# Kernel optimization log

Hardware: AMD Instinct MI355X
Metric: run time of the kernel (lower is better)

The kernel has to match this reference:

```python
import math
import jax, jax.numpy as jnp
from jax import lax

D_MODEL = 1024
BATCH = 2
SEQ = 16384
DEPTH = 2

N_A_LAYERS = DEPTH // 2
N_B_LAYERS = DEPTH - N_A_LAYERS
MEM_TOKENS = 256
D_FF = 2816
HEAD_DIM = 64
MEM_HEADS = 4
MEM_WIDTH = MEM_HEADS * HEAD_DIM
MLSTM_HEADS = 4
MLSTM_HEAD_DIM = 192
MLSTM_WIDTH = MLSTM_HEADS * MLSTM_HEAD_DIM
MLSTM_CHUNK = 128
CONV_WIDTH = 4
DILATED_GROUPS = ((128, 1), (512, 4), (2048, 16))
HEADS_PER_GROUP = 4
N_DIL_HEADS = HEADS_PER_GROUP * len(DILATED_GROUPS)
DIL_WIDTH = N_DIL_HEADS * HEAD_DIM
A_IN_WIDTH = 4 * MLSTM_WIDTH + 2 * MLSTM_HEADS + MEM_WIDTH
B_IN_WIDTH = DIL_WIDTH + MEM_WIDTH
NUM_BUCKETS = 32
MAX_DISTANCE = 2048
RMS_EPS = 1e-6
NEG_INF = -1e30
ATTN_SCALE = HEAD_DIM ** -0.5


def rms_norm(x, gain):
    xf = x.astype(jnp.float32)
    y = xf * lax.rsqrt(jnp.mean(xf * xf, axis=-1, keepdims=True) + RMS_EPS)
    return (y * gain.astype(jnp.float32)).astype(x.dtype)


def swiglu(h, w_gate, w_up, w_down):
    return (jax.nn.silu(h @ w_gate) * (h @ w_up)) @ w_down


def causal_conv(x, w):
    C = x.shape[-1]
    return lax.conv_general_dilated(x, w[:, None, :].astype(x.dtype), window_strides=(1,),
                                    padding=[(w.shape[0] - 1, 0)],
                                    dimension_numbers=('NWC', 'WIO', 'NWC'),
                                    feature_group_count=C)


def t5_causal_bucket(dist):
    max_exact = NUM_BUCKETS // 2
    d_f = jnp.maximum(dist, 1).astype(jnp.float32)
    large = max_exact + (jnp.log(d_f / max_exact) / math.log(MAX_DISTANCE / max_exact)
                         * (NUM_BUCKETS - max_exact)).astype(jnp.int32)
    large = jnp.minimum(large, NUM_BUCKETS - 1)
    return jnp.where(dist < max_exact, dist, large)


def mlstm_chunkwise(q, k, v, i_pre, f_pre):
    B, S, H, DK = q.shape
    DV = v.shape[-1]
    L = MLSTM_CHUNK
    NC = S // L
    f32 = jnp.float32

    def chunks(t):
        t = t.astype(f32).reshape(B, NC, L, H, *t.shape[3:])
        return jnp.moveaxis(t, 3, 2)

    qc = chunks(q)
    kc = chunks(k) * (DK ** -0.5)
    vc = chunks(v)
    ic = chunks(i_pre)
    logf = jax.nn.log_sigmoid(chunks(f_pre))
    b = jnp.cumsum(logf, axis=-1)
    b_last = b[..., -1]
    a = b_last[..., None] - b + ic

    def step(carry, xs):
        C, n, m = carry
        k_j, v_j, a_j, bl_j = xs
        m_new = jnp.maximum(bl_j + m, jnp.max(a_j, axis=-1))
        w = jnp.exp(a_j - m_new[..., None])
        decay = jnp.exp(bl_j + m - m_new)
        C_new = decay[..., None, None] * C + jnp.einsum('bhl,bhlk,bhlv->bhkv', w, k_j, v_j)
        n_new = decay[..., None] * n + jnp.einsum('bhl,bhlk->bhk', w, k_j)
        return (C_new, n_new, m_new), (C, n, m)

    init = (jnp.zeros((B, H, DK, DV), f32), jnp.zeros((B, H, DK), f32), jnp.zeros((B, H), f32))
    xs = (jnp.moveaxis(kc, 1, 0), jnp.moveaxis(vc, 1, 0), jnp.moveaxis(a, 1, 0), jnp.moveaxis(b_last, 1, 0))
    _, (C0, n0, m0) = lax.scan(step, init, xs)
    C0 = jnp.moveaxis(C0, 0, 1)
    n0 = jnp.moveaxis(n0, 0, 1)
    m0 = jnp.moveaxis(m0, 0, 1)

    causal = jnp.tril(jnp.ones((L, L), dtype=bool))
    Dlog = jnp.where(causal, b[..., :, None] - b[..., None, :] + ic[..., None, :], NEG_INF)
    g = b + m0[..., None]
    m_t = jnp.maximum(g, jnp.max(Dlog, axis=-1))
    W = jnp.exp(Dlog - m_t[..., None]) * jnp.einsum('bchtk,bchsk->bchts', qc, kc)
    inter = jnp.exp(g - m_t)
    num = jnp.einsum('bchts,bchsv->bchtv', W, vc) + inter[..., None] * jnp.einsum('bchtk,bchkv->bchtv', qc, C0)
    den = jnp.sum(W, axis=-1) + inter * jnp.einsum('bchtk,bchk->bcht', qc, n0)
    h = num / jnp.maximum(jnp.abs(den), jnp.exp(-m_t))[..., None]
    return jnp.moveaxis(h, 2, 3).reshape(B, S, H, DV)


def dilated_group_attention(q, k, v, bias_table, window, dilation):
    B, S, H, E = q.shape
    blk = window // dilation
    span = window
    Lp = -(-S // span) * span
    nb = Lp // span
    pad = ((0, 0), (0, Lp - S), (0, 0), (0, 0))

    def to_blocks(t):
        t = jnp.pad(t.astype(jnp.float32), pad).reshape(B, Lp // dilation, dilation, H, E)
        return jnp.transpose(t, (0, 2, 1, 3, 4)).reshape(B, dilation, nb, blk, H, E)

    qb = to_blocks(q)
    kb = to_blocks(k)
    vb = to_blocks(v)
    prev = lambda t: jnp.pad(t, ((0, 0), (0, 0), (1, 0), (0, 0), (0, 0), (0, 0)))[:, :, :-1]
    kk = jnp.concatenate([prev(kb), kb], axis=3)
    vv = jnp.concatenate([prev(vb), vb], axis=3)

    qi = jnp.arange(blk)[:, None]
    kj = jnp.arange(2 * blk)[None, :]
    m_off = qi + blk - kj
    band = (m_off >= 0) & (m_off <= blk)
    bucket = t5_causal_bucket(jnp.clip(m_off, 0, blk) * dilation)
    bias = jnp.transpose(bias_table.astype(jnp.float32)[bucket], (2, 0, 1))
    n_idx = jnp.arange(nb)[:, None, None]
    allowed = band[None] & ~((n_idx == 0) & (kj[None] < blk))

    s = jnp.einsum('brnqhe,brnkhe->brnhqk', qb, kk) * ATTN_SCALE + bias
    s = jnp.where(allowed[:, None], s, NEG_INF)
    mx = jnp.max(s, axis=-1, keepdims=True)
    p = jnp.exp(s - mx)
    den = jnp.sum(p, axis=-1)
    out = jnp.einsum('brnhqk,brnkhe->brnqhe', p, vv) / jnp.moveaxis(den, 3, 4)[..., None]
    lse = mx[..., 0] + jnp.log(den)

    out = jnp.transpose(out.reshape(B, dilation, Lp // dilation, H, E), (0, 2, 1, 3, 4)).reshape(B, Lp, H, E)[:, :S]
    lse = jnp.moveaxis(lse, 3, 4).reshape(B, dilation, Lp // dilation, H)
    lse = jnp.transpose(lse, (0, 2, 1, 3)).reshape(B, Lp, H)[:, :S]
    return out, lse


def memory_cross_attention(q_mem, mem_n, w_mem_kv, q_gain, k_gain):
    B, S, _ = q_mem.shape
    M = mem_n.shape[1]
    q = rms_norm(q_mem.reshape(B, S, MEM_HEADS, HEAD_DIM), q_gain)
    kv = mem_n @ w_mem_kv
    k = rms_norm(kv[..., :MEM_WIDTH].reshape(B, M, MEM_HEADS, HEAD_DIM), k_gain)
    v = kv[..., MEM_WIDTH:].reshape(B, M, MEM_HEADS, HEAD_DIM)
    s = jnp.einsum('bshe,bmhe->bhsm', q.astype(jnp.float32), k.astype(jnp.float32)) * ATTN_SCALE
    p = jax.nn.softmax(s, axis=-1)
    out = jnp.einsum('bhsm,bmhe->bshe', p, v.astype(jnp.float32))
    return out.reshape(B, S, MEM_WIDTH).astype(q_mem.dtype)


def mlstm_mixer(h, mem_n, w_in, conv_w, gate_bias, h_gain, w_out, w_mem_kv, mq_gain, mk_gain):
    B, S, _ = h.shape
    W = MLSTM_WIDTH
    p = h @ w_in
    qk = jax.nn.silu(causal_conv(p[..., :2 * W], conv_w))
    v = p[..., 2 * W:3 * W]
    o = p[..., 3 * W:4 * W]
    gates = p[..., 4 * W:4 * W + 2 * MLSTM_HEADS].astype(jnp.float32) + gate_bias.astype(jnp.float32)
    q_mem = p[..., 4 * W + 2 * MLSTM_HEADS:]
    heads = lambda t: t.reshape(B, S, MLSTM_HEADS, MLSTM_HEAD_DIM)
    cell = mlstm_chunkwise(heads(qk[..., :W]), heads(qk[..., W:]), heads(v),
                           gates[..., :MLSTM_HEADS], gates[..., MLSTM_HEADS:])
    cell = rms_norm(cell, h_gain).reshape(B, S, W)
    h_a = (jax.nn.sigmoid(o.astype(jnp.float32)) * cell).astype(h.dtype)
    h_m = memory_cross_attention(q_mem, mem_n, w_mem_kv, mq_gain, mk_gain)
    return jnp.concatenate([h_a, h_m], axis=-1) @ w_out


def dilated_mixer(h, mem_n, k_sh, v_sh, w_q, q_gain, w_out, rel_bias, w_mem_kv, mq_gain, mk_gain):
    B, S, _ = h.shape
    p = h @ w_q
    q_d = rms_norm(p[..., :DIL_WIDTH].reshape(B, S, len(DILATED_GROUPS), HEADS_PER_GROUP, HEAD_DIM), q_gain)
    outs, lses = [], []
    for g, (window, dilation) in enumerate(DILATED_GROUPS):
        table = rel_bias[:, g * HEADS_PER_GROUP:(g + 1) * HEADS_PER_GROUP]
        o_g, l_g = dilated_group_attention(q_d[:, :, g], k_sh[:, :, g], v_sh[:, :, g], table, window, dilation)
        outs.append(o_g)
        lses.append(l_g)
    outs = jnp.stack(outs, axis=2)
    alpha = jax.nn.softmax(jnp.stack(lses, axis=2), axis=2)
    h_d = (outs * alpha[..., None]).reshape(B, S, DIL_WIDTH).astype(h.dtype)
    h_m = memory_cross_attention(p[..., DIL_WIDTH:], mem_n, w_mem_kv, mq_gain, mk_gain)
    return jnp.concatenate([h_d, h_m], axis=-1) @ w_out


def setup_inputs(seed: int = 0) -> dict:
    key = jax.random.key(seed)
    ks = iter(jax.random.split(key, 40))
    nrm = lambda shape, scale: jax.random.normal(next(ks), shape, jnp.float32) * scale
    gain = lambda shape: 1.0 + nrm(shape, 0.02)
    D, F = D_MODEL, D_FF
    return {
        'x': nrm((BATCH, SEQ, D), 1.0),
        'mem': nrm((BATCH, MEM_TOKENS, D), 1.0),
        'ffn1_norm': gain((DEPTH, D)),
        'ffn1_w_gate': nrm((DEPTH, D, F), D ** -0.5),
        'ffn1_w_up': nrm((DEPTH, D, F), D ** -0.5),
        'ffn1_w_down': nrm((DEPTH, F, D), F ** -0.5),
        'ffn2_norm': gain((DEPTH, D)),
        'ffn2_w_gate': nrm((DEPTH, D, F), D ** -0.5),
        'ffn2_w_up': nrm((DEPTH, D, F), D ** -0.5),
        'ffn2_w_down': nrm((DEPTH, F, D), F ** -0.5),
        'mix_norm': gain((DEPTH, D)),
        'mem_norm': gain((DEPTH, D)),
        'w_mem_kv': nrm((DEPTH, D, 2 * MEM_WIDTH), D ** -0.5),
        'mem_q_norm': gain((DEPTH, HEAD_DIM)),
        'mem_k_norm': gain((DEPTH, HEAD_DIM)),
        'a_w_in': nrm((N_A_LAYERS, D, A_IN_WIDTH), D ** -0.5),
        'a_conv': nrm((N_A_LAYERS, CONV_WIDTH, 2 * MLSTM_WIDTH), CONV_WIDTH ** -0.5),
        'a_gate_bias': jnp.concatenate([nrm((N_A_LAYERS, MLSTM_HEADS), 0.1),
                                        3.0 + nrm((N_A_LAYERS, MLSTM_HEADS), 0.5)], axis=-1),
        'a_h_norm': gain((N_A_LAYERS, MLSTM_HEADS, MLSTM_HEAD_DIM)),
        'a_w_out': nrm((N_A_LAYERS, MLSTM_WIDTH + MEM_WIDTH, D), (MLSTM_WIDTH + MEM_WIDTH) ** -0.5),
        'b_w_q': nrm((N_B_LAYERS, D, B_IN_WIDTH), D ** -0.5),
        'b_q_norm': gain((N_B_LAYERS, HEAD_DIM)),
        'b_w_out': nrm((N_B_LAYERS, DIL_WIDTH + MEM_WIDTH, D), (DIL_WIDTH + MEM_WIDTH) ** -0.5),
        'kv_norm': gain((D,)),
        'w_kv': nrm((D, 2 * DIL_WIDTH), D ** -0.5),
        'kv_k_norm': gain((HEAD_DIM,)),
        'rel_bias': nrm((NUM_BUCKETS, N_DIL_HEADS), 0.3),
    }


def reference(x, mem, ffn1_norm, ffn1_w_gate, ffn1_w_up, ffn1_w_down,
              ffn2_norm, ffn2_w_gate, ffn2_w_up, ffn2_w_down,
              mix_norm, mem_norm, w_mem_kv, mem_q_norm, mem_k_norm,
              a_w_in, a_conv, a_gate_bias, a_h_norm, a_w_out,
              b_w_q, b_q_norm, b_w_out, kv_norm, w_kv, kv_k_norm, rel_bias):
    B, S, _ = x.shape
    n_groups = len(DILATED_GROUPS)
    k_sh = None
    v_sh = None
    for layer in range(DEPTH):
        x = x + 0.5 * swiglu(rms_norm(x, ffn1_norm[layer]), ffn1_w_gate[layer], ffn1_w_up[layer], ffn1_w_down[layer])
        h = rms_norm(x, mix_norm[layer])
        mem_n = rms_norm(mem, mem_norm[layer])
# ... rest of the reference not shown
```

## Files before the change

kernel.hip:

```cpp
#include <hip/hip_runtime.h>
#include <hip/hip_cooperative_groups.h>
#include <stdint.h>
#include <stdio.h>
namespace cg = cooperative_groups;

typedef unsigned short bf16_t;
typedef __attribute__((ext_vector_type(8))) short bf16x8;
typedef __attribute__((ext_vector_type(4))) float f32x4;
#define LAS __attribute__((address_space(3)))
#define VMWAIT() asm volatile("s_waitcnt vmcnt(0)" ::: "memory")

constexpr int kT = 32768, kS = 16384;
constexpr int NTHR = 512, NWAVE = 8;
constexpr float EPS = 1e-6f;

constexpr size_t GU_SZ = 5632ull * 1024, DN_SZ = 1024ull * 2816, KV_SZ = 1536ull * 1024, IN_SZ = 3584ull * 1024,
                 SQ_SZ = 1024ull * 1024, MKV_SZ = 512ull * 1024;
constexpr size_t W_GU0 = 0, W_GU1 = GU_SZ, W_GU2 = 2 * GU_SZ, W_KV = 3 * GU_SZ, W_GU3 = W_KV + KV_SZ,
                 W_DN0 = W_GU3 + GU_SZ, W_DN1 = W_DN0 + DN_SZ, W_DN2 = W_DN1 + DN_SZ, W_DN3 = W_DN2 + DN_SZ,
                 W_IN = W_DN3 + DN_SZ, W_AOUT = W_IN + IN_SZ, W_BQ = W_AOUT + SQ_SZ, W_BOUT = W_BQ + SQ_SZ,
                 W_MKV0 = W_BOUT + SQ_SZ, W_MKV1 = W_MKV0 + MKV_SZ, W_END = W_MKV1 + MKV_SZ;
constexpr size_t PSZ = (size_t)kT * 768 * 2;
constexpr size_t OFF_W = 0;
constexpr size_t OFF_XB = (W_END * 2 + 255) / 256 * 256;
constexpr size_t OFF_R1 = OFF_XB + (size_t)kT * 1024 * 2;
constexpr size_t OFF_R2 = OFF_R1 + 4 * PSZ;
constexpr size_t OFF_CAT = OFF_R2 + 2 * PSZ;
constexpr size_t OFF_SSQ = OFF_CAT + (size_t)kT * 1024 * 2;
constexpr size_t OFF_G = OFF_SSQ + (size_t)kT * 16 * 4;
constexpr size_t OFF_MEMB = OFF_G + (size_t)kT * 8 * 4;
constexpr size_t OFF_SSQM = OFF_MEMB + 512ull * 1024 * 2;
constexpr size_t OFF_KMEM = OFF_SSQM + 512ull * 16 * 4;
constexpr size_t OFF_VMEM = OFF_KMEM + 2ull * 512 * 256 * 2;
constexpr size_t OFF_U = OFF_VMEM + 2ull * 512 * 256 * 2;
constexpr size_t OFF_BC = OFF_U + 1024ull * 128 * 4;
constexpr size_t OFF_EW = OFF_BC + 1024ull * 128 * 4;
constexpr size_t OFF_UMAX = OFF_EW + 1024ull * 128 * 2;
constexpr size_t OFF_BL = OFF_UMAX + 4096;
constexpr size_t OFF_M0 = OFF_BL + 4096;
constexpr size_t OFF_BAR = OFF_M0 + 4096;
constexpr size_t OFF_VTOK = OFF_BAR + 16384;
constexpr size_t OFF_DC = OFF_VTOK + 2ull * 512 * 256 * 2;
constexpr size_t OFF_CS = OFF_DC + 4096;
constexpr size_t OFF_END = OFF_CS + 8ull * 208 * 192 * 2;

struct Params {
  const float *x, *mem, *ffn1_norm, *ffn1_wg, *ffn1_wu, *ffn1_wd, *ffn2_norm, *ffn2_wg, *ffn2_wu, *ffn2_wd, *mix_norm,
      *mem_norm, *w_mem_kv, *mem_q_norm, *mem_k_norm, *a_w_in, *a_conv, *a_gate_bias, *a_h_norm, *a_w_out, *b_w_q,
      *b_q_norm, *b_w_out, *kv_norm, *w_kv, *kv_k_norm, *rel_bias;
  float* out;
  char* ws;
};

__shared__ __attribute__((aligned(16))) char smem[146432];

__device__ __forceinline__ bf16_t f2bf(float f) {
  uint32_t u = __float_as_uint(f);
  u += 0x7fffu + ((u >> 16) & 1u);
  return (bf16_t)(u >> 16);
}
__device__ __forceinline__ float bf2f(bf16_t h) { return __uint_as_float(((uint32_t)h) << 16); }
__device__ __forceinline__ float bflo(uint32_t u) { return __uint_as_float(u << 16); }
__device__ __forceinline__ float bfhi(uint32_t u) { return __uint_as_float(u & 0xffff0000u); }
__device__ __forceinline__ uint32_t pack2(float a, float b) { uint32_t r; asm("v_cvt_pk_bf16_f32 %0, %1, %2" : "=v"(r) : "v"(a), "v"(b)); return r; }
__device__ __forceinline__ float dot8(uint4 a, uint4 b) {
  return bflo(a.x) * bflo(b.x) + bfhi(a.x) * bfhi(b.x) + bflo(a.y) * bflo(b.y) + bfhi(a.y) * bfhi(b.y) +
         bflo(a.z) * bflo(b.z) + bfhi(a.z) * bfhi(b.z) + bflo(a.w) * bflo(b.w) + bfhi(a.w) * bfhi(b.w);
}
__device__ __forceinline__ float wave_sum(float v) {
  for (int o = 32; o > 0; o >>= 1) v += __shfl_xor(v, o);
  return v;
}
__device__ __forceinline__ float wave_max(float v) {
  for (int o = 32; o > 0; o >>= 1) v = fmaxf(v, __shfl_xor(v, o));
  return v;
}
__device__ __forceinline__ float dpp_ror_(float v, int) { return v; }
#define DPP_ROR_ADD(v, ctrl) v += __builtin_bit_cast(float, __builtin_amdgcn_update_dpp(0, __builtin_bit_cast(int, v), ctrl, 0xf, 0xf, false))
__device__ __forceinline__ float sum16(float v) {
  DPP_ROR_ADD(v, 0x128); DPP_ROR_ADD(v, 0x124); DPP_ROR_ADD(v, 0x122); DPP_ROR_ADD(v, 0x121);
  return v;
}
#define DPP_ROR_MAX(v, ctrl) v = fmaxf(v, __builtin_bit_cast(float, __builtin_amdgcn_update_dpp(0, __builtin_bit_cast(int, v), ctrl, 0xf, 0xf, false)))
__device__ __forceinline__ float max16(float v) {
  DPP_ROR_MAX(v, 0x128); DPP_ROR_MAX(v, 0x124); DPP_ROR_MAX(v, 0x122); DPP_ROR_MAX(v, 0x121);
  return v;
}
__device__ __forceinline__ float sigmoidf_(float x) { return __builtin_amdgcn_rcpf(1.f + __expf(-x)); }

struct WJob { size_t dst; int Nd, K; };
__device__ __forceinline__ WJob wjob(int j) {
  switch (j) {
    case 0: return {W_GU0, 5632, 1024};
    case 1: return {W_GU1, 5632, 1024};
    case 2: return {W_GU2, 5632, 1024};
    case 3: return {W_GU3, 5632, 1024};
    case 4: return {W_DN0, 1024, 2816};
    case 5: return {W_DN1, 1024, 2816};
    case 6: return {W_DN2, 1024, 2816};
    case 7: return {W_DN3, 1024, 2816};
    case 8: return {W_IN, 3584, 1024};
    case 9: return {W_AOUT, 1024, 1024};
    case 10: return {W_BQ, 1024, 1024};
    case 11: return {W_BOUT, 1024, 1024};
    case 12: return {W_KV, 1536, 1024};
    case 13: return {W_MKV0, 512, 1024};
    default: return {W_MKV1, 512, 1024};
  }
}
__device__ __forceinline__ int headmap(int r256) { const int bj = r256 >> 7, hh = (r256 & 127) >> 5, i = r256 & 31; return hh * 64 + bj * 32 + i; }
__device__ __forceinline__ void wsrc(const Params& P, int j, int n, const float*& p, int& ld, const float*& gain) {
  p = nullptr; ld = 0; gain = nullptr;
  if (j < 4) {
    int layer = j >> 1, which = j & 1;
    int pn = n >> 8, r = n & 255, bj = r >> 7, col = pn * 128 + (r & 127);
    const float* wg = which ? P.ffn2_wg : P.ffn1_wg;
    const float* wu = which ? P.ffn2_wu : P.ffn1_wu;
    p = (bj ? wu : wg) + (size_t)layer * 1024 * 2816 + col;
    ld = 2816;
    gain = (which ? P.ffn2_norm : P.ffn1_norm) + layer * 1024;
  } else if (j < 8) {
    int i = j - 4, layer = i >> 1, which = i & 1;
    p = (which ? P.ffn2_wd : P.ffn1_wd) + (size_t)layer * 2816 * 1024 + n;
    ld = 1024;
  } else if (j == 8) {
    int col = -1;
    if (n < 3072) col = n; else if (n < 3328) col = 3080 + headmap(n - 3072); else if (n < 3336) col = 3072 + (n - 3328);
    if (col >= 0) { p = P.a_w_in + col; ld = 3336; }
    gain = P.mix_norm;
  } else if (j == 9) { p = P.a_w_out + n; ld = 1024; }
  else if (j == 10) { p = P.b_w_q + (n & ~255) + headmap(n & 255); ld = 1024; gain = P.mix_norm + 1024; }
  else if (j == 11) { p = P.b_w_out + n; ld = 1024; }
  else if (j == 12) { int col = (n < 768) ? ((n & ~255) + headmap(n & 255)) : n; p = P.w_kv + col; ld = 1536; gain = P.kv_norm; }
  else { int l = j - 13; int col = (n < 256) ? headmap(n) : n; p = P.w_mem_kv + (size_t)l * 1024 * 512 + col; ld = 512; gain = P.mem_norm + l * 1024; }
}

__device__ __forceinline__ void wave_convert(const Params& P, int widx, int nwv, bool early) {
  bf16_t* W = (bf16_t*)(P.ws + OFF_W);
  const int lane = threadIdx.x & 63;
  int base = 0;
  for (int j = 0; j < 15; ++j) {
    const bool is_early = (j == 0 || j == 4 || j == 8 || j >= 13);
    if (is_early != early) continue;
    WJob wj = wjob(j);
    const int tk_cnt = wj.K >> 6, ntile = (wj.Nd >> 6) * tk_cnt;
    const int first = (widx + nwv - (base % nwv)) % nwv;
    for (int t = first; t < ntile; t += nwv) {
      const int tn = t / tk_cnt, tk = t - tn * tk_cnt, n = (tn << 6) + lane, k0 = tk << 6;
      const float* sp; int ld; const float* gain;
      wsrc(P, j, n, sp, ld, gain);
      float v[64];
#pragma unroll
      for (int k = 0; k < 64; ++k) v[k] = sp ? sp[(size_t)(k0 + k) * ld] : 0.f;
      if (gain) {
#pragma unroll
        for (int k4 = 0; k4 < 16; ++k4) {
          const float4 g4 = *(const float4*)(gain + k0 + k4 * 4);
          v[k4 * 4 + 0] *= g4.x; v[k4 * 4 + 1] *= g4.y; v[k4 * 4 + 2] *= g4.z; v[k4 * 4 + 3] *= g4.w;
        }
      }
      VMWAIT();
      bf16_t* dst = W + wj.dst + (size_t)n * wj.K + k0;
#pragma unroll
      for (int k8 = 0; k8 < 8; ++k8) {
        uint4 o;
        o.x = pack2(v[k8 * 8 + 0], v[k8 * 8 + 1]); o.y = pack2(v[k8 * 8 + 2], v[k8 * 8 + 3]);
        o.z = pack2(v[k8 * 8 + 4], v[k8 * 8 + 5]); o.w = pack2(v[k8 * 8 + 6], v[k8 * 8 + 7]);
        *(uint4*)(dst + k8 * 8) = o;
      }
    }
    base += ntile;
  }
}

__device__ __forceinline__ void phase_convert(const Params& P) {
  bf16_t* W = (bf16_t*)(P.ws + OFF_W);
  float* sT = (float*)smem;
  const int tid = threadIdx.x;
  wave_convert(P, (int)(blockIdx.x * NWAVE + (threadIdx.x >> 6)), (int)(gridDim.x * NWAVE), true);
  bf16_t* xb = (bf16_t*)(P.ws + OFF_XB);
  float* ssq = (float*)(P.ws + OFF_SSQ);
  bf16_t* memb = (bf16_t*)(P.ws + OFF_MEMB);
  float* ssqm = (float*)(P.ws + OFF_SSQM);
  const int lane = tid & 63, gw = blockIdx.x * NWAVE + (tid >> 6), nw = gridDim.x * NWAVE;
  for (int row = gw; row < kT + 512; row += nw) {
    const float* src = (row < kT) ? (P.x + (size_t)row * 1024) : (P.mem + (size_t)(row - kT) * 1024);
    bf16_t* dst = (row < kT) ? (xb + (size_t)row * 1024) : (memb + (size_t)(row - kT) * 1024);
    float* sq = (row < kT) ? (ssq + (size_t)row * 16) : (ssqm + (size_t)(row - kT) * 16);
    float ss = 0.f;
#pragma unroll
    for (int i = 0; i < 4; ++i) {
      float4 v = ((const float4*)src)[lane + 64 * i];
      ss += v.x * v.x + v.y * v.y + v.z * v.z + v.w * v.w;
      uint2 o; o.x = pack2(v.x, v.y); o.y = pack2(v.z, v.w);
      ((uint2*)dst)[lane + 64 * i] = o;
    }
    ss = wave_sum(ss);
    if (lane < 16) sq[lane] = (lane == 0) ? ss : 0.f;
  }
}

constexpr int G8_BM = 256, G8_BK = 64, G8_HALF = 128, G8_HTB = G8_HALF * G8_BK * 2, G8_NXCD = 8, G8_WGM = 8;
__device__ __forceinline__ int lds_byte(int r, int c) { const int st = (r >> 4) * 2 + (c >> 5), rr = r & 15, cc = c & 31, ob = rr * 64 + cc * 2; return st * 1024 + (ob ^ (((ob >> 9) & 1) << 5)); }
__device__ __forceinline__ void stage_rc(int b, int& R, int& C) { const int st = b / 1024, sb = b % 1024, swz = sb ^ (((sb >> 9) & 1) << 5); R = (st >> 1) * 16 + swz / 64; C = (st & 1) * 32 + (swz % 64) / 2; }
__device__ __forceinline__ int perm32(int rho) { const int n = rho >> 4, i = rho & 15; return 8 * (i >> 2) + 4 * n + (i & 3); }
struct Unit { int pm, pn; };
struct StaticOrder {
  int nM, nN, nwg, G, c;
  __device__ void init(int M, int N, int G_, int c_) { nM = M / G8_BM; nN = N / G8_BM; nwg = nM * nN; G = G_; c = c_; }
  __device__ bool next(int i, Unit& u) const {
    const long L = (long)i * G + c; if (L >= nwg) return false;
    int wgid = (int)L; { const int q = nwg / G8_NXCD, r = nwg % G8_NXCD, xcd = wgid % G8_NXCD, off = wgid / G8_NXCD; wgid = (xcd < r ? xcd * (q + 1) : r * (q + 1) + (xcd - r) * q) + off; }
    const int nig = G8_WGM * nN, gid = wgid / nig, fm = gid * G8_WGM, gsz = (nM - fm) < G8_WGM ? (nM - fm) : G8_WGM;
    u.pm = fm + ((wgid % nig) % gsz); u.pn = (wgid % nig) / gsz; return true;
  }
};

__device__ __forceinline__ float rstd_row(const float* ssq, size_t row) {
  const float4* q = (const float4*)(ssq + row * 16);
  float4 a = q[0], b = q[1], c = q[2], d = q[3];
  float s = ((a.x + a.y) + (a.z + a.w)) + ((b.x + b.y) + (b.z + b.w)) + ((c.x + c.y) + (c.z + c.w)) + ((d.x + d.y) + (d.z + d.w));
  return rsqrtf(s * (1.f / 1024.f) + EPS);
}
template <class Epi>
// ... 375 lines not shown
        if (spos - 3 + j >= 0) xv[j] = *(const uint4*)(src - (ptrdiff_t)(3 - j) * 768);
        const float4* wp = (const float4*)(P.a_conv + j * 1536 + 768 + h * 192 + ch);
        w0[j] = wp[0]; w1[j] = wp[1];
      }
      VMWAIT();
      float a[8] = {0.f, 0.f, 0.f, 0.f, 0.f, 0.f, 0.f, 0.f};
#pragma unroll
      for (int j = 0; j < 4; ++j) {
        a[0] += w0[j].x * bflo(xv[j].x); a[1] += w0[j].y * bfhi(xv[j].x); a[2] += w0[j].z * bflo(xv[j].y); a[3] += w0[j].w * bfhi(xv[j].y);
        a[4] += w1[j].x * bflo(xv[j].z); a[5] += w1[j].y * bfhi(xv[j].z); a[6] += w1[j].z * bflo(xv[j].w); a[7] += w1[j].w * bfhi(xv[j].w);
      }
#pragma unroll
      for (int e = 0; e < 8; ++e) a[e] = a[e] / (1.f + __expf(-a[e])) * kscale;
      uint4 o; o.x = pack2(a[0], a[1]); o.y = pack2(a[2], a[3]); o.z = pack2(a[4], a[5]); o.w = pack2(a[6], a[7]);
      *(uint4*)(kc + (tok0 + t) * 768 + h * 192 + ch) = o;
      *(uint4*)(sX + t * 200 + ch) = o;
    }
    __syncthreads();
    for (int it = tid; it < 192 * 16; it += NTHR) {
      const int k = it >> 4, lg = it & 15;
      uint4 o;
      o.x = (uint32_t)sX[(lg * 8 + 0) * 200 + k] | ((uint32_t)sX[(lg * 8 + 1) * 200 + k] << 16);
      o.y = (uint32_t)sX[(lg * 8 + 2) * 200 + k] | ((uint32_t)sX[(lg * 8 + 3) * 200 + k] << 16);
      o.z = (uint32_t)sX[(lg * 8 + 4) * 200 + k] | ((uint32_t)sX[(lg * 8 + 5) * 200 + k] << 16);
      o.w = (uint32_t)sX[(lg * 8 + 6) * 200 + k] | ((uint32_t)sX[(lg * 8 + 7) * 200 + k] << 16);
      *(uint4*)(kTt + ((size_t)item * 192 + k) * 128 + lg * 8) = o;
    }
    __syncthreads();
    for (int it = tid; it < 128 * 24; it += NTHR) {
      const int t = it / 24, ch = (it - t * 24) * 8;
      uint4 v = *(const uint4*)(Pv + (tok0 + t) * 768 + h * 192 + ch);
      *(uint4*)(sX + t * 200 + ch) = v;
    }
    __syncthreads();
    for (int it = tid; it < 192 * 16; it += NTHR) {
      const int k = it >> 4, lg = it & 15;
      uint4 o;
      o.x = (uint32_t)sX[(lg * 8 + 0) * 200 + k] | ((uint32_t)sX[(lg * 8 + 1) * 200 + k] << 16);
      o.y = (uint32_t)sX[(lg * 8 + 2) * 200 + k] | ((uint32_t)sX[(lg * 8 + 3) * 200 + k] << 16);
      o.z = (uint32_t)sX[(lg * 8 + 4) * 200 + k] | ((uint32_t)sX[(lg * 8 + 5) * 200 + k] << 16);
      o.w = (uint32_t)sX[(lg * 8 + 6) * 200 + k] | ((uint32_t)sX[(lg * 8 + 7) * 200 + k] << 16);
      *(uint4*)(VT + ((size_t)item * 192 + k) * 128 + lg * 8) = o;
    }
  }
}

__device__ __forceinline__ void phase_scan(const Params& P) {
  const bf16_t* kTt = (const bf16_t*)(P.ws + OFF_R2);
  const bf16_t* VT = kTt + (size_t)kT * 768;
  const bf16_t* eW = (const bf16_t*)(P.ws + OFF_EW);
  const float* umaxA = (const float*)(P.ws + OFF_UMAX);
  const float* blA = (const float*)(P.ws + OFF_BL);
  float* m0A = (float*)(P.ws + OFF_M0);
  float* DcA = (float*)(P.ws + OFF_DC);
  bf16_t* CS = (bf16_t*)(P.ws + OFF_CS);
  bf16_t* C0T = (bf16_t*)(P.ws + OFF_R1) + (size_t)kT * 768;
  const int lane = threadIdx.x & 63, wid = threadIdx.x >> 6, nw = gridDim.x * NWAVE;
  const int r = lane & 15, q = lane >> 4;
  for (int unit = wid * gridDim.x + blockIdx.x; unit < 832; unit += nw) {
    const int sc2 = unit / 416, u2 = unit - sc2 * 416, ca = sc2 * 64;
    const int bh = u2 / 52, rem = u2 - bh * 52, mv = rem >> 2, nk = rem & 3;
    const bf16_t* vt_base = VT + ((size_t)bh * 128 * 192 + (mv < 12 ? mv : 0) * 16 + r) * 128 + q * 8;
    const bf16_t* kt_base = kTt + ((size_t)bh * 128 * 192 + nk * 48 + r) * 128 + q * 8;
    const bf16_t* ew_base = eW + (size_t)bh * 128 * 128 + q * 8;
    bf16_t* c0_base = C0T + ((size_t)bh * 128 * 208 + mv * 16 + q * 4) * 192 + nk * 48 + r;
    f32x4 acc[3];
#pragma unroll
    for (int n = 0; n < 3; ++n) acc[n] = (f32x4){0.f, 0.f, 0.f, 0.f};
    float m = 0.f;
    for (int i = 0; i < ca; ++i) { const float bli = blA[bh * 128 + i], umi = umaxA[bh * 128 + i]; m = fmaxf(bli + m, bli + umi); }
    const float m_a = m;
    float dsum = 0.f;
    uint4 A[4], B[3][4], E[4];
    float bl, um;
#define SCAN_LOAD(A_, B_, E_, bl_, um_, cc)                                                            \
  do {                                                                                                 \
    _Pragma("unroll") for (int ks = 0; ks < 4; ++ks) {                                                 \
      A_[ks] = *(const uint4*)(vt_base + (size_t)(cc) * 192 * 128 + ks * 32);                          \
      E_[ks] = *(const uint4*)(ew_base + (size_t)(cc) * 128 + ks * 32);                                \
      _Pragma("unroll") for (int n = 0; n < 3; ++n)                                                    \
        B_[n][ks] = *(const uint4*)(kt_base + (size_t)(cc) * 192 * 128 + (size_t)n * 16 * 128 + ks * 32); \
    }                                                                                                  \
    bl_ = blA[bh * 128 + (cc)]; um_ = umaxA[bh * 128 + (cc)];                                          \
  } while (0)
    SCAN_LOAD(A, B, E, bl, um, ca);
    VMWAIT();
    for (int c = ca; c < ca + 64; ++c) {
#pragma unroll
      for (int n = 0; n < 3; ++n)
#pragma unroll
        for (int j = 0; j < 4; ++j) c0_base[(size_t)c * 208 * 192 + j * 192 + n * 16] = f2bf(acc[n][j]);
      if (rem == 0 && lane == 0) { m0A[bh * 128 + c] = m; DcA[bh * 128 + c] = sc2 ? __expf(dsum + m_a - m) : 0.f; }
      uint4 nA[4], nB[3][4], nE[4];
      float nbl = 0.f, num = 0.f;
      const int cn = (c + 1 < ca + 64) ? c + 1 : c;
      SCAN_LOAD(nA, nB, nE, nbl, num, cn);
      const float mn = fmaxf(bl + m, bl + um);
      const float decay = __expf(bl + m - mn), sc = __expf(um + bl - mn);
      m = mn;
      dsum += bl;
      f32x4 U[3];
#pragma unroll
      for (int n = 0; n < 3; ++n) U[n] = (f32x4){0.f, 0.f, 0.f, 0.f};
#pragma unroll
      for (int ks = 0; ks < 4; ++ks) {
        uint4 af;
        if (mv < 12) af = mul_bf16x8(A[ks], E[ks]);
        else af = (r == 0) ? E[ks] : make_uint4(0u, 0u, 0u, 0u);
#pragma unroll
        for (int n = 0; n < 3; ++n)
          U[n] = __builtin_amdgcn_mfma_f32_16x16x32_bf16(u4_to_frag(af), u4_to_frag(B[n][ks]), U[n], 0, 0, 0);
      }
#pragma unroll
      for (int n = 0; n < 3; ++n)
#pragma unroll
        for (int j = 0; j < 4; ++j) acc[n][j] = acc[n][j] * decay + sc * U[n][j];
      VMWAIT();
#pragma unroll
      for (int ks = 0; ks < 4; ++ks) {
        A[ks] = nA[ks]; E[ks] = nE[ks];
#pragma unroll
        for (int n = 0; n < 3; ++n) B[n][ks] = nB[n][ks];
      }
      bl = nbl; um = num;
    }
    if (sc2 == 0) {
      bf16_t* cs_base = CS + ((size_t)bh * 208 + mv * 16 + q * 4) * 192 + nk * 48 + r;
#pragma unroll
      for (int n = 0; n < 3; ++n)
#pragma unroll
        for (int j = 0; j < 4; ++j) cs_base[j * 192 + n * 16] = f2bf(acc[n][j]);
    }
#undef SCAN_LOAD
  }
}

__device__ __forceinline__ void phase_chunk(const Params& P) {
  const bf16_t* Pq = (const bf16_t*)(P.ws + OFF_R1);
  const bf16_t* Po = Pq + (size_t)3 * kT * 768;
  const bf16_t* C0T = Pq + (size_t)kT * 768;
  const bf16_t* kc = (const bf16_t*)(P.ws + OFF_XB);
  const bf16_t* VT = (const bf16_t*)(P.ws + OFF_R2) + (size_t)kT * 768;
  const float* uArr = (const float*)(P.ws + OFF_U);
  const float* bArr = (const float*)(P.ws + OFF_BC);
  const float* m0A = (const float*)(P.ws + OFF_M0);
  const float* DcA = (const float*)(P.ws + OFF_DC);
  const bf16_t* CS = (const bf16_t*)(P.ws + OFF_CS);
  bf16_t* Cat = (bf16_t*)(P.ws + OFF_CAT);
  bf16_t* sQ = (bf16_t*)smem;
  float* sU = (float*)(smem + 51200);
  float* sMx = (float*)(smem + 51712);
  float* sBt = (float*)(smem + 52224);
  float* sCw = (float*)(smem + 52736);
  const int tid = threadIdx.x, lane = tid & 63, wid = tid >> 6, r = lane & 15, q = lane >> 4;
  bf16_t* sWw = (bf16_t*)(smem + 55808) + wid * (16 * 136);
  for (int item = blockIdx.x; item < 1024; item += gridDim.x) {
    const int bh = item >> 7, c = item & 127, b = bh >> 2, h = bh & 3;
    const size_t tok0 = (size_t)b * kS + (size_t)c * 128;
    __syncthreads();
    for (int i = tid; i < 768; i += NTHR) { int j = i / 192, ch = i - j * 192; sCw[i] = P.a_conv[j * 1536 + h * 192 + ch]; }
    if (tid < 128) { sU[tid] = uArr[(size_t)item * 128 + tid]; sBt[tid] = bArr[(size_t)item * 128 + tid]; }
    const float m0 = m0A[item];
    __syncthreads();
    if (tid < 128) {
      float mx = m0;
      for (int s2 = 0; s2 <= tid; ++s2) mx = fmaxf(mx, sU[s2]);
      sMx[tid] = mx;
    }
    for (int it = tid; it < 128 * 24; it += NTHR) {
      const int t = it / 24, ch = (it - t * 24) * 8;
      const int spos = c * 128 + t;
      const bf16_t* src = Pq + (tok0 + t) * 768 + h * 192 + ch;
      float a[8] = {0.f, 0.f, 0.f, 0.f, 0.f, 0.f, 0.f, 0.f};
#pragma unroll
      for (int j = 0; j < 4; ++j) {
        uint4 xv = make_uint4(0u, 0u, 0u, 0u);
        if (spos - 3 + j >= 0) xv = *(const uint4*)(src - (ptrdiff_t)(3 - j) * 768);
        const float* w = sCw + j * 192 + ch;
        a[0] += w[0] * bflo(xv.x); a[1] += w[1] * bfhi(xv.x); a[2] += w[2] * bflo(xv.y); a[3] += w[3] * bfhi(xv.y);
        a[4] += w[4] * bflo(xv.z); a[5] += w[5] * bfhi(xv.z); a[6] += w[6] * bflo(xv.w); a[7] += w[7] * bfhi(xv.w);
      }
#pragma unroll
      for (int e = 0; e < 8; ++e) a[e] = a[e] / (1.f + __expf(-a[e]));
      uint4 o; o.x = pack2(a[0], a[1]); o.y = pack2(a[2], a[3]); o.z = pack2(a[4], a[5]); o.w = pack2(a[6], a[7]);
      *(uint4*)(sQ + t * 200 + ch) = o;
    }
    __syncthreads();
    {
      const int t0 = wid * 16, nmax = t0 >> 4, ks2max = (t0 + 15) >> 5;
      {
        bf16x8 Qf[6];
#pragma unroll
        for (int ks = 0; ks < 6; ++ks) Qf[ks] = *(const bf16x8*)(sQ + (t0 + r) * 200 + ks * 32 + q * 8);
        float mxr[4];
#pragma unroll
        for (int j = 0; j < 4; ++j) mxr[j] = sMx[t0 + q * 4 + j];
#pragma unroll
        for (int n = 0; n < 8; ++n) {
          f32x4 sa = (f32x4){0.f, 0.f, 0.f, 0.f};
          if (n <= nmax) {
            uint4 Kf[6];
#pragma unroll
            for (int ks = 0; ks < 6; ++ks) Kf[ks] = *(const uint4*)(kc + (tok0 + n * 16 + r) * 768 + h * 192 + ks * 32 + q * 8);
#pragma unroll
            for (int ks = 0; ks < 6; ++ks) sa = __builtin_amdgcn_mfma_f32_16x16x32_bf16(Qf[ks], u4_to_frag(Kf[ks]), sa, 0, 0, 0);
          }
          const int scol = n * 16 + r;
          const float us = sU[scol];
#pragma unroll
          for (int j = 0; j < 4; ++j) {
            const int trow = t0 + q * 4 + j;
            float w = (n <= nmax && scol <= trow) ? __expf(us - mxr[j]) * sa[j] : 0.f;
            sWw[(q * 4 + j) * 136 + scol] = f2bf(w);
          }
        }
      }
      f32x4 acc[13];
#pragma unroll
      for (int nv = 0; nv < 13; ++nv) acc[nv] = (f32x4){0.f, 0.f, 0.f, 0.f};
      if (c >= 64) {
#pragma unroll 1
        for (int ks = 0; ks < 6; ++ks) {
          const bf16x8 qf = *(const bf16x8*)(sQ + (t0 + r) * 200 + ks * 32 + q * 8);
          uint4 Bf[13];
#pragma unroll
          for (int nv = 0; nv < 13; ++nv) Bf[nv] = *(const uint4*)(CS + ((size_t)bh * 208 + nv * 16 + r) * 192 + ks * 32 + q * 8);
#pragma unroll
          for (int nv = 0; nv < 13; ++nv) acc[nv] = __builtin_amdgcn_mfma_f32_16x16x32_bf16(qf, u4_to_frag(Bf[nv]), acc[nv], 0, 0, 0);
        }
        const float Dc = DcA[item];
#pragma unroll
        for (int nv = 0; nv < 13; ++nv) acc[nv] = acc[nv] * Dc;
      }
#pragma unroll 1
      for (int ks = 0; ks < 6; ++ks) {
        const bf16x8 qf = *(const bf16x8*)(sQ + (t0 + r) * 200 + ks * 32 + q * 8);
        uint4 Bf[13];
#pragma unroll
        for (int nv = 0; nv < 13; ++nv) Bf[nv] = *(const uint4*)(C0T + ((size_t)item * 208 + nv * 16 + r) * 192 + ks * 32 + q * 8);
#pragma unroll
        for (int nv = 0; nv < 13; ++nv) acc[nv] = __builtin_amdgcn_mfma_f32_16x16x32_bf16(qf, u4_to_frag(Bf[nv]), acc[nv], 0, 0, 0);
      }
#pragma unroll
      for (int j = 0; j < 4; ++j) {
        const float inter = __expf(m0 - sMx[t0 + q * 4 + j]);
#pragma unroll
        for (int nv = 0; nv < 13; ++nv) acc[nv][j] *= inter;
      }
#pragma unroll 1
      for (int ks2 = 0; ks2 <= ks2max; ++ks2) {
        const bf16x8 wf = *(const bf16x8*)(sWw + r * 136 + ks2 * 32 + q * 8);
        uint4 Bf[12];
#pragma unroll
        for (int nv = 0; nv < 12; ++nv) Bf[nv] = *(const uint4*)(VT + ((size_t)item * 192 + nv * 16 + r) * 128 + ks2 * 32 + q * 8);
#pragma unroll
        for (int nv = 0; nv < 12; ++nv) acc[nv] = __builtin_amdgcn_mfma_f32_16x16x32_bf16(wf, u4_to_frag(Bf[nv]), acc[nv], 0, 0, 0);
        const uint32_t one2 = (r == 0) ? 0x3F803F80u : 0u;
        acc[12] = __builtin_amdgcn_mfma_f32_16x16x32_bf16(wf, u4_to_frag(make_uint4(one2, one2, one2, one2)), acc[12], 0, 0, 0);
      }
      float hg[12];
#pragma unroll
      for (int nv = 0; nv < 12; ++nv) hg[nv] = P.a_h_norm[h * 192 + nv * 16 + r];
#pragma unroll 1
      for (int j = 0; j < 4; ++j) {
        const int trow = t0 + q * 4 + j;
        const size_t tok = tok0 + trow;
        float og[12];
#pragma unroll
        for (int nv = 0; nv < 12; ++nv) og[nv] = bf2f(Po[tok * 768 + h * 192 + nv * 16 + r]);
        float accj[13];
#pragma unroll
        for (int nv = 0; nv < 13; ++nv) accj[nv] = (j == 0) ? acc[nv][0] : (j == 1) ? acc[nv][1] : (j == 2) ? acc[nv][2] : acc[nv][3];
        const float den = __shfl(accj[12], lane & 48);
        const float mt = sBt[trow] + sMx[trow];
        const float inv = 1.f / fmaxf(fabsf(den), __expf(-mt));
        float ss = 0.f;
#pragma unroll
        for (int nv = 0; nv < 12; ++nv) { accj[nv] *= inv; ss += accj[nv] * accj[nv]; }
        ss = sum16(ss);
        const float rstd = rsqrtf(ss * (1.f / 192.f) + EPS);
        VMWAIT();
#pragma unroll
        for (int nv = 0; nv < 12; ++nv)
          Cat[tok * 1024 + h * 192 + nv * 16 + r] = f2bf(accj[nv] * rstd * hg[nv] * sigmoidf_(og[nv]));
      }
    }
// ... 251 lines not shown
#define ONLY_PHASE -1
#endif
#ifndef SKIP12
#define SKIP12 0
#endif
#ifndef SKIP14
#define SKIP14 0
#endif
#define PH(n) (ONLY_PHASE < 0 || ONLY_PHASE == (n))

__device__ __forceinline__ char* launder(char* p) { asm volatile("" : "+s"(p)); return p; }
__global__ void __launch_bounds__(512, 2) fwd_megakernel(Params P, int pb, int pe) {
#define W ((bf16_t*)(wsl + OFF_W))
#define xb ((bf16_t*)(wsl + OFF_XB))
#define H ((bf16_t*)(wsl + OFF_R1))
#define Pbase ((bf16_t*)(wsl + OFF_R1))
#define Ksh ((bf16_t*)(wsl + OFF_R2))
#define Vsh (Ksh + (size_t)kT * 768)
#define Cat ((bf16_t*)(wsl + OFF_CAT))
#define ssq ((float*)(wsl + OFF_SSQ))
#define G ((float*)(wsl + OFF_G))
#define memb ((bf16_t*)(wsl + OFF_MEMB))
#define ssqm ((float*)(wsl + OFF_SSQM))
#define Kmem ((bf16_t*)(wsl + OFF_KMEM))
#define Vmem ((bf16_t*)(wsl + OFF_VMEM))
  if (pe < -12345) cg::this_grid().sync();
  volatile LAS unsigned* xst_ = (volatile LAS unsigned*)(smem + 131072);
  if (threadIdx.x == 0) { xst_[0] = 0u; xst_[1] = 0u; }
  __syncthreads();
  XcdBarrier xbar_;
  xbar_.bar = (unsigned*)(P.ws + OFF_BAR); xbar_.x = 0; xbar_.st = xst_;
  if (pe - pb > 1) xbar_ = xcd_barrier_post((unsigned*)(P.ws + OFF_BAR), xst_);
  if (pb == 100) {
    char* wsl = P.ws;
    for (size_t i = (size_t)blockIdx.x * NTHR + threadIdx.x; i < (size_t)kT * 1024; i += (size_t)gridDim.x * NTHR) P.out[i] = bf2f(Cat[i]);
    return;
  }
  {
    if (pb <= 0 && 0 < pe && PH(0)) { char* wsl = launder(P.ws); Params Q = P; Q.ws = wsl; (void)Q; phase_convert(Q); }
    if (pb <= 0 && 0 + 1 < pe) grid_barrier();
    if (pb <= 1 && 1 < pe && PH(1)) { char* wsl = launder(P.ws); Params Q = P; Q.ws = wsl; (void)Q; gemm8(xb, W + W_GU0, kT, 5632, 1024, Epi8Swiglu{ssq, H}); }
    if (pb <= 1 && 1 + 1 < pe) grid_barrier();
    if (pb <= 2 && 2 < pe && PH(2)) { char* wsl = launder(P.ws); Params Q = P; Q.ws = wsl; (void)Q; { gemm8(H, W + W_DN0, kT, 1024, 2816, Epi8Resid{P.x, P.out, xb, ssq, 0.5f});
      gemm8(memb, W + W_MKV0, 512, 512, 1024, Epi8MemKv{ssqm, Kmem, (bf16_t*)(wsl + OFF_VTOK), P.mem_k_norm}, 64);
      gemm8(memb, W + W_MKV1, 512, 512, 1024, Epi8MemKv{ssqm, Kmem + 512 * 256, (bf16_t*)(wsl + OFF_VTOK) + 512 * 256, P.mem_k_norm + 64}, 192);
    } }
    if (pb <= 2 && 2 + 1 < pe) grid_barrier();
    if (pb <= 3 && 3 < pe && PH(3)) { char* wsl = launder(P.ws); Params Q = P; Q.ws = wsl; (void)Q; {
      gemm8(xb, W + W_IN, kT, 3584, 1024, Epi8InProj{ssq, Pbase, Cat, G, P.mem_q_norm, P.a_gate_bias});
    } }
    if (pb <= 3 && 3 + 1 < pe) grid_barrier();
    if (pb <= 4 && 4 < pe && PH(4)) { char* wsl = launder(P.ws); Params Q = P; Q.ws = wsl; (void)Q; { memv_transpose((const bf16_t*)(wsl + OFF_VTOK), Vmem); phase_prep(Q); } }
    if (pb <= 4 && 4 + 1 < pe) grid_barrier();
    if (pb <= 5 && 5 < pe && PH(5)) { char* wsl = launder(P.ws); Params Q = P; Q.ws = wsl; (void)Q; phase_scan(Q); { const int wv = (int)(threadIdx.x >> 6) * (int)gridDim.x + (int)blockIdx.x, tot = (int)gridDim.x * NWAVE; if (tot > 832 + 64) { memattn_mfma(Q, 0, wv - 832, tot - 832); if (wv >= 832) wave_convert(Q, wv - 832, tot - 832, false); } else { memattn_mfma(Q, 0, wv, tot); wave_convert(Q, wv, tot, false); } } }
    if (pb <= 5 && 5 + 1 < pe) grid_barrier();
    if (pb <= 6 && 6 < pe && PH(6)) { char* wsl = launder(P.ws); Params Q = P; Q.ws = wsl; (void)Q; phase_chunk(Q); }
    if (pb <= 6 && 6 + 1 < pe) grid_barrier();
    if (pb <= 7 && 7 < pe && PH(7)) { char* wsl = launder(P.ws); Params Q = P; Q.ws = wsl; (void)Q; gemm8(Cat, W + W_AOUT, kT, 1024, 1024, Epi8Resid{P.out, P.out, xb, ssq, 1.f}); }
    if (pb <= 7 && 7 + 1 < pe) grid_barrier();
    if (pb <= 8 && 8 < pe && PH(8)) { char* wsl = launder(P.ws); Params Q = P; Q.ws = wsl; (void)Q; gemm8(xb, W + W_GU1, kT, 5632, 1024, Epi8Swiglu{ssq, H}); }
    if (pb <= 8 && 8 + 1 < pe) grid_barrier();
    if (pb <= 9 && 9 < pe && PH(9)) { char* wsl = launder(P.ws); Params Q = P; Q.ws = wsl; (void)Q; gemm8(H, W + W_DN1, kT, 1024, 2816, Epi8Resid{P.out, P.out, xb, ssq, 0.5f}); }
    if (pb <= 9 && 9 + 1 < pe) grid_barrier();
    if (pb <= 10 && 10 < pe && PH(10)) { char* wsl = launder(P.ws); Params Q = P; Q.ws = wsl; (void)Q; gemm8(xb, W + W_GU2, kT, 7168, 1024, Epi8KvFfn{ssq, H, Ksh, Cat, P.kv_k_norm}); }
    if (pb <= 10 && 10 + 1 < pe) grid_barrier();
    if (pb <= 11 && 11 < pe && PH(11)) { char* wsl = launder(P.ws); Params Q = P; Q.ws = wsl; (void)Q; { gemm8(H, W + W_DN2, kT, 1024, 2816, Epi8Resid{P.out, P.out, xb, ssq, 0.5f}); phase_vtranspose(Cat, Vsh); } }
    if (pb <= 11 && 11 + 1 < pe) grid_barrier();
    if (pb <= 12 && 12 < pe && PH(12) && !SKIP12) { char* wsl = launder(P.ws); Params Q = P; Q.ws = wsl; (void)Q; gemm8(xb, W + W_BQ, kT, 1024, 1024, Epi8QProj{ssq, Cat, P.b_q_norm, P.mem_q_norm + 64}); }
    if (pb <= 12 && 12 + 1 < pe) grid_barrier();
    if (pb <= 13 && 13 < pe && PH(13)) { char* wsl = launder(P.ws); Params Q = P; Q.ws = wsl; (void)Q; { phase_dilated_mfma(Q); memattn_mfma(Q, 1, (int)blockIdx.x * NWAVE + (int)(threadIdx.x >> 6), (int)gridDim.x * NWAVE); } }
    if (pb <= 13 && 13 + 1 < pe) grid_barrier();
    if (pb <= 14 && 14 < pe && PH(14) && !SKIP14) { char* wsl = launder(P.ws); Params Q = P; Q.ws = wsl; (void)Q; gemm8(Cat, W + W_BOUT, kT, 1024, 1024, Epi8Resid{P.out, P.out, xb, ssq, 1.f}); }
    if (pb <= 14 && 14 + 1 < pe) grid_barrier();
    if (pb <= 15 && 15 < pe && PH(15)) { char* wsl = launder(P.ws); Params Q = P; Q.ws = wsl; (void)Q; gemm8(xb, W + W_GU3, kT, 5632, 1024, Epi8Swiglu{ssq, H}); }
    if (pb <= 15 && 15 + 1 < pe) grid_barrier();
    if (pb <= 16 && 16 < pe && PH(16)) { char* wsl = launder(P.ws); Params Q = P; Q.ws = wsl; (void)Q; gemm8(H, W + W_DN3, kT, 1024, 2816, Epi8Resid{P.out, P.out, nullptr, ssq, 0.5f}); }
  }
}
#undef W
#undef xb
#undef H
#undef Pbase
#undef Ksh
#undef Vsh
#undef Cat
#undef ssq
#undef G
#undef memb
#undef ssqm
#undef Kmem
#undef Vmem

extern "C" void kernel_launch(void* const* d_in, const int* in_sizes, int n_in, void* d_out, int out_size, void* d_ws,
                              size_t ws_size, hipStream_t stream) {
  (void)in_sizes; (void)n_in; (void)out_size;
  static int grid_blocks = 0;
  if (!grid_blocks) {
    int dev = 0, cus = 0, per_cu = 0;
    hipGetDevice(&dev);
    hipDeviceGetAttribute(&cus, hipDeviceAttributeMultiprocessorCount, dev);
    hipOccupancyMaxActiveBlocksPerMultiprocessor(&per_cu, fwd_megakernel, NTHR, 0);
    if (per_cu > 1) per_cu = 1;
    grid_blocks = cus * per_cu;
    if (ws_size < OFF_END) fprintf(stderr, "workspace too small: %zu < %zu\n", ws_size, (size_t)OFF_END);
  }
  Params p{};
  const float** pf = (const float**)&p;
// ... 21 lines not shown
```

Before: 3.942 ms.

## Drop split scan with carry-state fixup; add atomic work queue for weight conversion

Replaces the two-way split mLSTM inter-chunk scan (832 units with carry state CS/Dc and a correction GEMM in the chunk phase) with a single sequential 128-step scan over 416 units. This removes the extra carry MFMA work, the Dc and CS buffers, and the serial prefix-decay loop, but it doubles the serial scan length per wave. The late weight conversion now draws tiles from an atomic counter work queue, so waves that finish early pick up more tiles for load balance. The counter is placed in the barrier region and is not visibly reset, so it must start at zero on each launch.

```diff
diff --git a/kernel.hip b/kernel.hip
--- a/kernel.hip
+++ b/kernel.hip
@@ -40,9 +40,7 @@
 constexpr size_t OFF_M0 = OFF_BL + 4096;
 constexpr size_t OFF_BAR = OFF_M0 + 4096;
 constexpr size_t OFF_VTOK = OFF_BAR + 16384;
-constexpr size_t OFF_DC = OFF_VTOK + 2ull * 512 * 256 * 2;
-constexpr size_t OFF_CS = OFF_DC + 4096;
-constexpr size_t OFF_END = OFF_CS + 8ull * 208 * 192 * 2;
+constexpr size_t OFF_END = OFF_VTOK + 2ull * 512 * 256 * 2;
 
 struct Params {
   const float *x, *mem, *ffn1_norm, *ffn1_wg, *ffn1_wu, *ffn1_wd, *ffn2_norm, *ffn2_wg, *ffn2_wu, *ffn2_wd, *mix_norm,
@@ -135,41 +133,64 @@
   else { int l = j - 13; int col = (n < 256) ? headmap(n) : n; p = P.w_mem_kv + (size_t)l * 1024 * 512 + col; ld = 512; gain = P.mem_norm + l * 1024; }
 }
 
+__device__ __forceinline__ void convert_tile(const Params& P, int j, int t, int lane) {
+  bf16_t* W = (bf16_t*)(P.ws + OFF_W);
+  WJob wj = wjob(j);
+  const int tk_cnt = wj.K >> 6;
+  const int tn = t / tk_cnt, tk = t - tn * tk_cnt, n = (tn << 6) + lane, k0 = tk << 6;
+  const float* sp; int ld; const float* gain;
+  wsrc(P, j, n, sp, ld, gain);
+  float v[64];
+#pragma unroll
+  for (int k = 0; k < 64; ++k) v[k] = sp ? sp[(size_t)(k0 + k) * ld] : 0.f;
+  if (gain) {
+#pragma unroll
+    for (int k4 = 0; k4 < 16; ++k4) {
+      const float4 g4 = *(const float4*)(gain + k0 + k4 * 4);
+      v[k4 * 4 + 0] *= g4.x; v[k4 * 4 + 1] *= g4.y; v[k4 * 4 + 2] *= g4.z; v[k4 * 4 + 3] *= g4.w;
+    }
+  }
+  VMWAIT();
+  bf16_t* dst = W + wj.dst + (size_t)n * wj.K + k0;
+#pragma unroll
+  for (int k8 = 0; k8 < 8; ++k8) {
+    uint4 o;
+    o.x = pack2(v[k8 * 8 + 0], v[k8 * 8 + 1]); o.y = pack2(v[k8 * 8 + 2], v[k8 * 8 + 3]);
+    o.z = pack2(v[k8 * 8 + 4], v[k8 * 8 + 5]); o.w = pack2(v[k8 * 8 + 6], v[k8 * 8 + 7]);
+    *(uint4*)(dst + k8 * 8) = o;
+  }
+}
 __device__ __forceinline__ void wave_convert(const Params& P, int widx, int nwv, bool early) {
-  bf16_t* W = (bf16_t*)(P.ws + OFF_W);
   const int lane = threadIdx.x & 63;
   int base = 0;
   for (int j = 0; j < 15; ++j) {
     const bool is_early = (j == 0 || j == 4 || j == 8 || j >= 13);
     if (is_early != early) continue;
     WJob wj = wjob(j);
-    const int tk_cnt = wj.K >> 6, ntile = (wj.Nd >> 6) * tk_cnt;
+    const int ntile = (wj.Nd >> 6) * (wj.K >> 6);
     const int first = (widx + nwv - (base % nwv)) % nwv;
-    for (int t = first; t < ntile; t += nwv) {
-      const int tn = t / tk_cnt, tk = t - tn * tk_cnt, n = (tn << 6) + lane, k0 = tk << 6;
-      const float* sp; int ld; const float* gain;
-      wsrc(P, j, n, sp, ld, gain);
-      float v[64];
-#pragma unroll
-      for (int k = 0; k < 64; ++k) v[k] = sp ? sp[(size_t)(k0 + k) * ld] : 0.f;
-      if (gain) {
-#pragma unroll
-        for (int k4 = 0; k4 < 16; ++k4) {
-          const float4 g4 = *(const float4*)(gain + k0 + k4 * 4);
-          v[k4 * 4 + 0] *= g4.x; v[k4 * 4 + 1] *= g4.y; v[k4 * 4 + 2] *= g4.z; v[k4 * 4 + 3] *= g4.w;
-        }
-      }
-      VMWAIT();
-      bf16_t* dst = W + wj.dst + (size_t)n * wj.K + k0;
-#pragma unroll
-      for (int k8 = 0; k8 < 8; ++k8) {
-        uint4 o;
-        o.x = pack2(v[k8 * 8 + 0], v[k8 * 8 + 1]); o.y = pack2(v[k8 * 8 + 2], v[k8 * 8 + 3]);
-        o.z = pack2(v[k8 * 8 + 4], v[k8 * 8 + 5]); o.w = pack2(v[k8 * 8 + 6], v[k8 * 8 + 7]);
-        *(uint4*)(dst + k8 * 8) = o;
-      }
-    }
+    for (int t = first; t < ntile; t += nwv) convert_tile(P, j, t, lane);
     base += ntile;
+  }
+}
+__device__ __forceinline__ void wave_convert_queue(const Params& P, unsigned* counter) {
+  const int lane = threadIdx.x & 63;
+  for (;;) {
+    unsigned t0 = 0;
+    if (lane == 0) t0 = __hip_atomic_fetch_add(counter, 2u, __ATOMIC_RELAXED, __HIP_MEMORY_SCOPE_AGENT);
+    t0 = (unsigned)__builtin_amdgcn_readfirstlane((int)t0);
+    if (t0 >= 7488u) break;
+#pragma unroll 1
+    for (int e = 0; e < 2; ++e) {
+      int t = (int)t0 + e;
+      if (t >= 7488) break;
+      int j;
+      if (t < 4224) { j = 1 + t / 1408; t -= (j - 1) * 1408; }
+      else if (t < 6336) { t -= 4224; j = 5 + t / 704; t -= (j - 5) * 704; }
+      else if (t < 7104) { t -= 6336; j = 9 + t / 256; t -= (j - 9) * 256; }
+      else { t -= 7104; j = 12; }
+      convert_tile(P, j, t, lane);
+    }
   }
 }
 
@@ -651,14 +672,11 @@
   const float* umaxA = (const float*)(P.ws + OFF_UMAX);
   const float* blA = (const float*)(P.ws + OFF_BL);
   float* m0A = (float*)(P.ws + OFF_M0);
-  float* DcA = (float*)(P.ws + OFF_DC);
-  bf16_t* CS = (bf16_t*)(P.ws + OFF_CS);
   bf16_t* C0T = (bf16_t*)(P.ws + OFF_R1) + (size_t)kT * 768;
   const int lane = threadIdx.x & 63, wid = threadIdx.x >> 6, nw = gridDim.x * NWAVE;
   const int r = lane & 15, q = lane >> 4;
-  for (int unit = wid * gridDim.x + blockIdx.x; unit < 832; unit += nw) {
-    const int sc2 = unit / 416, u2 = unit - sc2 * 416, ca = sc2 * 64;
-    const int bh = u2 / 52, rem = u2 - bh * 52, mv = rem >> 2, nk = rem & 3;
+  for (int unit = wid * gridDim.x + blockIdx.x; unit < 416; unit += nw) {
+    const int bh = unit / 52, rem = unit - bh * 52, mv = rem >> 2, nk = rem & 3;
     const bf16_t* vt_base = VT + ((size_t)bh * 128 * 192 + (mv < 12 ? mv : 0) * 16 + r) * 128 + q * 8;
     const bf16_t* kt_base = kTt + ((size_t)bh * 128 * 192 + nk * 48 + r) * 128 + q * 8;
     const bf16_t* ew_base = eW + (size_t)bh * 128 * 128 + q * 8;
@@ -667,9 +685,6 @@
 #pragma unroll
     for (int n = 0; n < 3; ++n) acc[n] = (f32x4){0.f, 0.f, 0.f, 0.f};
     float m = 0.f;
-    for (int i = 0; i < ca; ++i) { const float bli = blA[bh * 128 + i], umi = umaxA[bh * 128 + i]; m = fmaxf(bli + m, bli + umi); }
-    const float m_a = m;
-    float dsum = 0.f;
     uint4 A[4], B[3][4], E[4];
     float bl, um;
 #define SCAN_LOAD(A_, B_, E_, bl_, um_, cc)                                                            \
@@ -682,22 +697,21 @@
     }                                                                                                  \
     bl_ = blA[bh * 128 + (cc)]; um_ = umaxA[bh * 128 + (cc)];                                          \
   } while (0)
-    SCAN_LOAD(A, B, E, bl, um, ca);
+    SCAN_LOAD(A, B, E, bl, um, 0);
     VMWAIT();
-    for (int c = ca; c < ca + 64; ++c) {
+    for (int c = 0; c < 128; ++c) {
 #pragma unroll
       for (int n = 0; n < 3; ++n)
 #pragma unroll
         for (int j = 0; j < 4; ++j) c0_base[(size_t)c * 208 * 192 + j * 192 + n * 16] = f2bf(acc[n][j]);
-      if (rem == 0 && lane == 0) { m0A[bh * 128 + c] = m; DcA[bh * 128 + c] = sc2 ? __expf(dsum + m_a - m) : 0.f; }
+      if (rem == 0 && lane == 0) m0A[bh * 128 + c] = m;
       uint4 nA[4], nB[3][4], nE[4];
       float nbl = 0.f, num = 0.f;
-      const int cn = (c + 1 < ca + 64) ? c + 1 : c;
+      const int cn = (c + 1 < 128) ? c + 1 : c;
       SCAN_LOAD(nA, nB, nE, nbl, num, cn);
       const float mn = fmaxf(bl + m, bl + um);
       const float decay = __expf(bl + m - mn), sc = __expf(um + bl - mn);
       m = mn;
-      dsum += bl;
       f32x4 U[3];
 #pragma unroll
       for (int n = 0; n < 3; ++n) U[n] = (f32x4){0.f, 0.f, 0.f, 0.f};
@@ -722,13 +736,6 @@
         for (int n = 0; n < 3; ++n) B[n][ks] = nB[n][ks];
       }
       bl = nbl; um = num;
-    }
-    if (sc2 == 0) {
-      bf16_t* cs_base = CS + ((size_t)bh * 208 + mv * 16 + q * 4) * 192 + nk * 48 + r;
-#pragma unroll
-      for (int n = 0; n < 3; ++n)
-#pragma unroll
-        for (int j = 0; j < 4; ++j) cs_base[j * 192 + n * 16] = f2bf(acc[n][j]);
     }
 #undef SCAN_LOAD
   }
@@ -743,8 +750,6 @@
   const float* uArr = (const float*)(P.ws + OFF_U);
   const float* bArr = (const float*)(P.ws + OFF_BC);
   const float* m0A = (const float*)(P.ws + OFF_M0);
-  const float* DcA = (const float*)(P.ws + OFF_DC);
-  const bf16_t* CS = (const bf16_t*)(P.ws + OFF_CS);
   bf16_t* Cat = (bf16_t*)(P.ws + OFF_CAT);
   bf16_t* sQ = (bf16_t*)smem;
   float* sU = (float*)(smem + 51200);
@@ -817,20 +822,6 @@
       f32x4 acc[13];
 #pragma unroll
       for (int nv = 0; nv < 13; ++nv) acc[nv] = (f32x4){0.f, 0.f, 0.f, 0.f};
-      if (c >= 64) {
-#pragma unroll 1
-        for (int ks = 0; ks < 6; ++ks) {
-          const bf16x8 qf = *(const bf16x8*)(sQ + (t0 + r) * 200 + ks * 32 + q * 8);
-          uint4 Bf[13];
-#pragma unroll
-          for (int nv = 0; nv < 13; ++nv) Bf[nv] = *(const uint4*)(CS + ((size_t)bh * 208 + nv * 16 + r) * 192 + ks * 32 + q * 8);
-#pragma unroll
-          for (int nv = 0; nv < 13; ++nv) acc[nv] = __builtin_amdgcn_mfma_f32_16x16x32_bf16(qf, u4_to_frag(Bf[nv]), acc[nv], 0, 0, 0);
-        }
-        const float Dc = DcA[item];
-#pragma unroll
-        for (int nv = 0; nv < 13; ++nv) acc[nv] = acc[nv] * Dc;
-      }
 #pragma unroll 1
       for (int ks = 0; ks < 6; ++ks) {
         const bf16x8 qf = *(const bf16x8*)(sQ + (t0 + r) * 200 + ks * 32 + q * 8);
@@ -1188,7 +1179,7 @@
     if (pb <= 3 && 3 + 1 < pe) grid_barrier();
     if (pb <= 4 && 4 < pe && PH(4)) { char* wsl = launder(P.ws); Params Q = P; Q.ws = wsl; (void)Q; { memv_transpose((const bf16_t*)(wsl + OFF_VTOK), Vmem); phase_prep(Q); } }
     if (pb <= 4 && 4 + 1 < pe) grid_barrier();
-    if (pb <= 5 && 5 < pe && PH(5)) { char* wsl = launder(P.ws); Params Q = P; Q.ws = wsl; (void)Q; phase_scan(Q); { const int wv = (int)(threadIdx.x >> 6) * (int)gridDim.x + (int)blockIdx.x, tot = (int)gridDim.x * NWAVE; if (tot > 832 + 64) { memattn_mfma(Q, 0, wv - 832, tot - 832); if (wv >= 832) wave_convert(Q, wv - 832, tot - 832, false); } else { memattn_mfma(Q, 0, wv, tot); wave_convert(Q, wv, tot, false); } } }
+    if (pb <= 5 && 5 < pe && PH(5)) { char* wsl = launder(P.ws); Params Q = P; Q.ws = wsl; (void)Q; phase_scan(Q); { const int wv = (int)(threadIdx.x >> 6) * (int)gridDim.x + (int)blockIdx.x, tot = (int)gridDim.x * NWAVE; if (tot > 416 + 64) { memattn_mfma(Q, 0, wv - 416, tot - 416); wave_convert_queue(Q, (unsigned*)(wsl + OFF_BAR) + 3584); } else { memattn_mfma(Q, 0, wv, tot); wave_convert(Q, wv, tot, false); } } }
     if (pb <= 5 && 5 + 1 < pe) grid_barrier();
     if (pb <= 6 && 6 < pe && PH(6)) { char* wsl = launder(P.ws); Params Q = P; Q.ws = wsl; (void)Q; phase_chunk(Q); }
     if (pb <= 6 && 6 + 1 < pe) grid_barrier();
```

New measurement: 3.938 ms. About the same (-0.1%).
